# Performance work log

Measured on AMD Instinct MI355X. Metric: run time of the kernel, lower is better.

## Reference

```python
"""Hybrid post-norm (DeepNorm) decoder trunk: DEPTH layers, each
  x <- LN(alpha*x + 0.5*SwiGLU_1(x))                 (macaron half-step FFN)
  x <- LN(alpha*x + Mixer(x))                        (parallel gated token mixers)
  x <- LN(alpha*x + 0.5*SwiGLU_2(x))                 (macaron half-step FFN)
Mixer(x): one combined input projection -> [u | v | q | k | val | gate_A | gate_B]
  branch A: chunked causal spatial gating unit (gMLP), 8 channel groups, 128x128
            lower-triangular position mixing per group inside 128-token chunks
  branch B: differential attention, 8 heads, head dim 64 (value dim 128), rotary,
            learned lambda, per-head RMSNorm scaled by (1 - lambda_init)
  merge:    sigmoid(gate_A)*(h_A W_A) + sigmoid(gate_B)*(h_B W_B), then W_out.
Input x: (BATCH, SEQ, D_MODEL) float32. Output: (BATCH, SEQ, D_MODEL).
"""
import math
import jax, jax.numpy as jnp
from jax import lax

D_MODEL = 1024
BATCH = 2
SEQ = 16384
DEPTH = 4

CHUNK = 128
N_SGU_GROUPS = 8
SGU_WIDTH = D_MODEL
SGU_GROUP = SGU_WIDTH // N_SGU_GROUPS
DIFF_HEAD_DIM = 64
N_DIFF_HEADS = D_MODEL // (2 * DIFF_HEAD_DIM)
DIFF_QK_WIDTH = N_DIFF_HEADS * 2 * DIFF_HEAD_DIM
DIFF_V_WIDTH = N_DIFF_HEADS * 2 * DIFF_HEAD_DIM
Q_BLOCK = 128
ROPE_THETA = 10000.0
N_BRANCH = 2
IN_WIDTH = 2 * SGU_WIDTH + 2 * DIFF_QK_WIDTH + DIFF_V_WIDTH + N_BRANCH * D_MODEL
SPLITS = [SGU_WIDTH, 2 * SGU_WIDTH, 2 * SGU_WIDTH + DIFF_QK_WIDTH,
          2 * SGU_WIDTH + 2 * DIFF_QK_WIDTH,
          2 * SGU_WIDTH + 2 * DIFF_QK_WIDTH + DIFF_V_WIDTH]
D_FF = 2816
ALPHA = (2.0 * DEPTH) ** 0.25
BETA = (8.0 * DEPTH) ** -0.25
LN_EPS = 1e-5


def _lambda_init(layer):
    return 0.8 - 0.6 * math.exp(-0.3 * layer)


def _layernorm(x, g, b):
    xf = x.astype(jnp.float32)
    mu = jnp.mean(xf, axis=-1, keepdims=True)
    var = jnp.mean(jnp.square(xf - mu), axis=-1, keepdims=True)
    y = (xf - mu) * lax.rsqrt(var + LN_EPS)
    return (y * g.astype(jnp.float32) + b.astype(jnp.float32)).astype(x.dtype)


def _rmsnorm(x, g):
    xf = x.astype(jnp.float32)
    y = xf * lax.rsqrt(jnp.mean(jnp.square(xf), axis=-1, keepdims=True) + LN_EPS)
    return (y * g.astype(jnp.float32)).astype(x.dtype)


def _swiglu(x, w1, w3, w2):
    return (jax.nn.silu(x @ w1) * (x @ w3)) @ w2


def _rope(x, cos, sin):
    c = cos[None, :, None, None, :]
    s = sin[None, :, None, None, :]
    xf = x.astype(jnp.float32)
    x1, x2 = jnp.split(xf, 2, axis=-1)
    out = jnp.concatenate([x1 * c - x2 * s, x2 * c + x1 * s], axis=-1)
    return out.astype(x.dtype)


def _chunked_sgu(u, v, g, b, w_s, b_s):
    bsz, seq, _ = v.shape
    v = _layernorm(v, g, b)
    n_chunks = seq // CHUNK
    vb = v.reshape(bsz, n_chunks, CHUNK, N_SGU_GROUPS, SGU_GROUP)
    causal = jnp.tril(jnp.ones((CHUNK, CHUNK), dtype=bool))
    w = jnp.where(causal[None], w_s, jnp.zeros((), w_s.dtype))
    s = jnp.einsum('gtr,bnrgc->bntgc', w, vb) + b_s.T[None, None, :, :, None]
    return u * s.reshape(bsz, seq, SGU_WIDTH).astype(u.dtype)


def _diff_attention(q, k, v, lam):
    bsz, seq = q.shape[:2]
    n_blocks = seq // Q_BLOCK
    qb = q.reshape(bsz, n_blocks, Q_BLOCK, N_DIFF_HEADS, 2, DIFF_HEAD_DIM).swapaxes(0, 1)
    k_pos = jnp.arange(seq)
    scale = DIFF_HEAD_DIM ** -0.5
    neg = jnp.finfo(jnp.float32).min

    def one_block(args):
        q_blk, i = args
        s = jnp.einsum('bqhmd,bkhmd->bhmqk', q_blk, k).astype(jnp.float32) * scale
        q_pos = i * Q_BLOCK + jnp.arange(Q_BLOCK)
        mask = k_pos[None, :] <= q_pos[:, None]
        s = jnp.where(mask, s, neg)
        p = jax.nn.softmax(s, axis=-1)
        a = p[:, :, 0] - lam * p[:, :, 1]
        return jnp.einsum('bhqk,bkhe->bqhe', a.astype(v.dtype), v)

    out = lax.map(one_block, (qb, jnp.arange(n_blocks)))
    return out.swapaxes(0, 1).reshape(bsz, seq, N_DIFF_HEADS, 2 * DIFF_HEAD_DIM)


def _mixer(x, layer, w_in, gate_b, sgu_ln_g, sgu_ln_b, sgu_w, sgu_b, lam, diff_ln_g,
           w_branch, w_out, cos, sin):
    bsz, seq, _ = x.shape
    z = x @ w_in
    u, v, q, k, val, gates = jnp.split(z, SPLITS, axis=-1)
    u = jax.nn.gelu(u, approximate=False)
    v = jax.nn.gelu(v, approximate=False)
    h_a = _chunked_sgu(u, v, sgu_ln_g, sgu_ln_b, sgu_w, sgu_b)
    q = _rope(q.reshape(bsz, seq, N_DIFF_HEADS, 2, DIFF_HEAD_DIM), cos, sin)
    k = _rope(k.reshape(bsz, seq, N_DIFF_HEADS, 2, DIFF_HEAD_DIM), cos, sin)
    val = val.reshape(bsz, seq, N_DIFF_HEADS, 2 * DIFF_HEAD_DIM)
    lam_init = _lambda_init(layer)
    lf = lam.astype(jnp.float32)
    lam_full = (jnp.exp(jnp.sum(lf[0] * lf[1])) - jnp.exp(jnp.sum(lf[2] * lf[3]))
                + lam_init)
    o = _diff_attention(q, k, val, lam_full)
    o = _rmsnorm(o, diff_ln_g) * (1.0 - lam_init)
    h_b = o.reshape(bsz, seq, DIFF_V_WIDTH)
    g = jax.nn.sigmoid(gates.reshape(bsz, seq, N_BRANCH, D_MODEL) + gate_b)
    m = g[:, :, 0] * (h_a @ w_branch[0]) + g[:, :, 1] * (h_b @ w_branch[1])
    return m @ w_out


def setup_inputs(seed: int = 0) -> dict:
    key = jax.random.key(seed)
    ks = jax.random.split(key, 20)
    f32 = jnp.float32
    nrm = lambda k, shape, s: jax.random.normal(k, shape, f32) * s
    x = jax.random.normal(ks[0], (BATCH, SEQ, D_MODEL), f32)
    w_in = nrm(ks[1], (DEPTH, D_MODEL, IN_WIDTH), D_MODEL ** -0.5)
    gate_b = nrm(ks[2], (DEPTH, N_BRANCH, D_MODEL), 0.02)
    sgu_ln_g = 1.0 + nrm(ks[3], (DEPTH, SGU_WIDTH), 0.02)
    sgu_ln_b = nrm(ks[4], (DEPTH, SGU_WIDTH), 0.02)
    sgu_w = nrm(ks[5], (DEPTH, N_SGU_GROUPS, CHUNK, CHUNK), CHUNK ** -0.5)
    sgu_b = 1.0 + nrm(ks[6], (DEPTH, N_SGU_GROUPS, CHUNK), 0.02)
    lam = nrm(ks[7], (DEPTH, 4, DIFF_HEAD_DIM), 0.1)
    diff_ln_g = 1.0 + nrm(ks[8], (DEPTH, 2 * DIFF_HEAD_DIM), 0.02)
    w_branch = jnp.concatenate([
        nrm(ks[9], (DEPTH, 1, SGU_WIDTH, D_MODEL), BETA * SGU_WIDTH ** -0.5),
        nrm(ks[10], (DEPTH, 1, DIFF_V_WIDTH, D_MODEL), BETA * DIFF_V_WIDTH ** -0.5)], axis=1)
    w_out = nrm(ks[11], (DEPTH, D_MODEL, D_MODEL), BETA * D_MODEL ** -0.5)
    ffn_w1 = nrm(ks[12], (DEPTH, 2, D_MODEL, D_FF), D_MODEL ** -0.5)
    ffn_w3 = nrm(ks[13], (DEPTH, 2, D_MODEL, D_FF), D_MODEL ** -0.5)
    ffn_w2 = nrm(ks[14], (DEPTH, 2, D_FF, D_MODEL), BETA * D_FF ** -0.5)
    ln_g = 1.0 + nrm(ks[15], (DEPTH, 3, D_MODEL), 0.02)
    ln_b = nrm(ks[16], (DEPTH, 3, D_MODEL), 0.02)
    return {"x": x, "w_in": w_in, "gate_b": gate_b, "sgu_ln_g": sgu_ln_g,
            "sgu_ln_b": sgu_ln_b, "sgu_w": sgu_w, "sgu_b": sgu_b, "lam": lam,
            "diff_ln_g": diff_ln_g, "w_branch": w_branch, "w_out": w_out,
            "ffn_w1": ffn_w1, "ffn_w3": ffn_w3, "ffn_w2": ffn_w2,
            "ln_g": ln_g, "ln_b": ln_b}


def reference(x, w_in, gate_b, sgu_ln_g, sgu_ln_b, sgu_w, sgu_b, lam, diff_ln_g,
              w_branch, w_out, ffn_w1, ffn_w3, ffn_w2, ln_g, ln_b):
    seq = x.shape[1]
    pos = jnp.arange(seq, dtype=jnp.float32)
    inv_freq = ROPE_THETA ** (-jnp.arange(0, DIFF_HEAD_DIM, 2, dtype=jnp.float32) / DIFF_HEAD_DIM)
    ang = pos[:, None] * inv_freq[None, :]
    cos, sin = jnp.cos(ang), jnp.sin(ang)
    for l in range(DEPTH):
        h = _swiglu(x, ffn_w1[l, 0], ffn_w3[l, 0], ffn_w2[l, 0])
        x = _layernorm(ALPHA * x + 0.5 * h, ln_g[l, 0], ln_b[l, 0])
        h = _mixer(x, l, w_in[l], gate_b[l], sgu_ln_g[l], sgu_ln_b[l], sgu_w[l], sgu_b[l],
                   lam[l], diff_ln_g[l], w_branch[l], w_out[l], cos, sin)
        x = _layernorm(ALPHA * x + h, ln_g[l, 1], ln_b[l, 1])
        h = _swiglu(x, ffn_w1[l, 1], ffn_w3[l, 1], ffn_w2[l, 1])
        x = _layernorm(ALPHA * x + 0.5 * h, ln_g[l, 2], ln_b[l, 2])
    return x
```

## Files before the change

### kernel.hip

```cpp
#include <hip/hip_runtime.h>
#include <hip/hip_cooperative_groups.h>
#include <cstdio>
#include <cstdint>
#include <cmath>
namespace cg = cooperative_groups;

#ifndef MK_COOP
#define MK_COOP 1
#endif

#define LAS __attribute__((address_space(3)))
typedef unsigned short bf16_t;
typedef short bf16x8 __attribute__((ext_vector_type(8)));
typedef short s16x4 __attribute__((ext_vector_type(4)));
typedef float f32x2 __attribute__((ext_vector_type(2)));
typedef float f32x4 __attribute__((ext_vector_type(4)));
typedef float f32x16 __attribute__((ext_vector_type(16)));
typedef unsigned u32x2 __attribute__((ext_vector_type(2)));
typedef unsigned u32x4 __attribute__((ext_vector_type(4)));

constexpr int SEQ = 16384, NB = 2, T = NB * SEQ, D = 1024, FF = 2816, INW = 7168, DEPTH = 4;
constexpr float LN_EPS = 1e-5f;
constexpr float ALPHA = 1.681792830507429f;
constexpr float C2 = 0.125f * 1.4426950408889634f;
// ... 302 lines not shown
        const float* gbp = gate_b + (mode == 2 ? (sec - 5) * 1024 + col0 : 0);
#pragma unroll
        for (int ai = 0; ai < 2; ++ai)
#pragma unroll
            for (int m = 0; m < 4; ++m) { const int row = row0 + ai * HALF + m * 16; bf16_t* rowp = dst + (size_t)row * pitch + col0;
                if (mode == 0) rowp = dst + ((size_t)(((row >> 14) * 8 + tl * 2) * SEQ + (row & (SEQ - 1)))) * 128 + wc * 32 + 8 * fq;
#pragma unroll
                for (int bj = 0; bj < 2; ++bj) { f32x4 v0 = acc[ai][bj][m][0], v1 = acc[ai][bj][m][1];
                    if (mode == 1) { f32x2 a = gelu_pk((f32x2){v0[0], v0[1]}), b = gelu_pk((f32x2){v0[2], v0[3]}), c = gelu_pk((f32x2){v1[0], v1[1]}), d = gelu_pk((f32x2){v1[2], v1[3]});
                        v0 = (f32x4){a.x, a.y, b.x, b.y}; v1 = (f32x4){c.x, c.y, d.x, d.y}; }
                    else if (mode == 2) { v0 = v0 + *(const f32x4*)(gbp + bj * HALF); v1 = v1 + *(const f32x4*)(gbp + bj * HALF + 4);
#pragma unroll
                        for (int i = 0; i < 4; ++i) { v0[i] = sigmoidf_(v0[i]); v1[i] = sigmoidf_(v1[i]); } }
                    u32x4 w; w.x = cvt_pk_bf16(v0[0], v0[1]); w.y = cvt_pk_bf16(v0[2], v0[3]); w.z = cvt_pk_bf16(v1[0], v1[1]); w.w = cvt_pk_bf16(v1[2], v1[3]);
                    *(u32x4*)(rowp + (mode == 0 ? (size_t)bj * SEQ * 128 : (size_t)bj * HALF)) = w; } }
    }
};
}

namespace att {
__device__ __forceinline__ int crow(int r, int hi) { return (r & 3) + 8 * (r >> 2) + 4 * hi; }
__device__ __forceinline__ void glds16(const void* gsrc, unsigned lds_dst) { unsigned keep;
    asm volatile("s_mov_b32 %0, m0\n\ts_mov_b32 m0, %2\n\ts_nop 0\n\tglobal_load_lds_dwordx4 %1, off\n\ts_mov_b32 m0, %0" : "=&s"(keep) : "v"(gsrc), "s"(lds_dst) : "memory"); }
typedef short v4i16_t __attribute__((ext_vector_type(4)));
__device__ __forceinline__ s16x4 vtr(LAS const unsigned char* p) { return __builtin_bit_cast(s16x4, __builtin_amdgcn_ds_read_tr16_b64_v4i16((LAS v4i16_t*)p)); }
#define ATT_MFMA(a, b, c) __builtin_amdgcn_mfma_f32_32x32x16_bf16(a, b, c, 0, 0, 0)
constexpr int STAGE = 32768;
constexpr int NSTAGE = 4;
constexpr int XOFF = 0;
constexpr int XRG = 32 * 136;
constexpr int WSOFF = NSTAGE * STAGE;

__device__ __forceinline__ float fadd_s(float a, float b) { float r = a + b; asm("" : "+v"(r)); return r; }
template <bool SLOW>
__device__ __forceinline__ void stepX(u32x4 (&pw)[4], f32x16& p1, float& l, f32x16& negm, const bf16x8 (&qr)[4], LAS const unsigned char* ka, LAS const unsigned char* kb, int kv0, int qpos, int hi, const bool first, LAS const unsigned char* vb, s16x4 (&vlo)[4], s16x4 (&vhh)[4]) {
    f32x16 p0;
    if (SLOW && first) {
#pragma unroll
        for (int r = 0; r < 16; ++r) negm[r] = 0.f;
    }
    bf16x8 kf[8];
#pragma unroll
    for (int d0 = 0; d0 < 4; ++d0) { LAS const unsigned char* kp = ((d0 & 1) ? kb : ka) + (d0 >> 1) * 512; kf[d0] = *(LAS const bf16x8*)(kp); }
#pragma unroll
    for (int d0 = 0; d0 < 4; ++d0) { LAS const unsigned char* kp = ((d0 & 1) ? kb : ka) + (d0 >> 1) * 512; kf[4 + d0] = *(LAS const bf16x8*)(kp + 4096); }
    __builtin_amdgcn_s_setprio(2);
    p0 = ATT_MFMA(kf[0], qr[0], negm);
#pragma unroll
    for (int d0 = 1; d0 < 4; ++d0) p0 = ATT_MFMA(kf[d0], qr[d0], p0);
    if (!SLOW) __builtin_amdgcn_sched_barrier(0);
    if (SLOW) {
        p1 = ATT_MFMA(kf[4], qr[0], negm);
#pragma unroll
        for (int d0 = 1; d0 < 4; ++d0) p1 = ATT_MFMA(kf[4 + d0], qr[d0], p1);
        __builtin_amdgcn_s_setprio(0);
        __builtin_amdgcn_sched_barrier(0);
    }
    if (SLOW) {
        int dq = qpos - kv0 - 4 * hi; asm volatile("" : "+v"(dq));
#pragma unroll
        for (int r = 0; r < 16; ++r) { const int cr = (r & 3) + 8 * (r >> 2); p0[r] = (cr > dq) ? -INFINITY : p0[r]; p1[r] = (cr + 32 > dq) ? -INFINITY : p1[r]; }
    }
    if (SLOW && first) {
        float rm = fmaxf(p0[0], p1[0]);
#pragma unroll
        for (int r = 1; r < 16; ++r) rm = fmaxf(rm, fmaxf(p0[r], p1[r]));
        rm = fmaxf(rm, __shfl_xor(rm, 32));
#pragma unroll
        for (int r = 0; r < 16; ++r) { p0[r] -= rm; p1[r] -= rm; negm[r] = -rm; }
    }
    float sa = 0.f, sb = 0.f;
    if (!SLOW) {
#pragma unroll
        for (int g = 0; g < 4; ++g) {
            p1 = (g == 0) ? ATT_MFMA(kf[4], qr[0], negm) : ATT_MFMA(kf[4 + g], qr[g], p1);
#pragma unroll
            for (int r = 4 * g; r < 4 * g + 4; r += 2) { p0[r] = __builtin_amdgcn_exp2f(p0[r]); p0[r + 1] = __builtin_amdgcn_exp2f(p0[r + 1]); sa = fadd_s(sa, p0[r]); sb = fadd_s(sb, p0[r + 1]); }
            if (g & 1) { const int w = g >> 1;
#pragma unroll
                for (int k = 0; k < 4; ++k) pw[w][k] = cvtpk_s(p0[8 * w + 2 * k], p0[8 * w + 2 * k + 1]); }
            __builtin_amdgcn_sched_barrier(0);
        }
        l += sa + sb;
        __builtin_amdgcn_s_setprio(0);
    } else {
#pragma unroll
        for (int r = 0; r < 16; r += 2) { p0[r] = __builtin_amdgcn_exp2f(p0[r]); p0[r + 1] = __builtin_amdgcn_exp2f(p0[r + 1]); sa = fadd_s(sa, p0[r]); sb = fadd_s(sb, p0[r + 1]); }
        l += sa + sb;
#pragma unroll
        for (int k = 0; k < 4; ++k) { pw[0][k] = cvtpk_s(p0[2 * k], p0[2 * k + 1]); pw[1][k] = cvtpk_s(p0[8 + 2 * k], p0[8 + 2 * k + 1]); }
    }
#pragma unroll
    for (int j = 0; j < 4; ++j) { vlo[j] = vtr(vb + j * 4096); vhh[j] = vtr(vb + j * 4096 + 512); }
}
__device__ __forceinline__ void stepY(f32x16 (&o)[4], u32x4 (&pw)[4], f32x16& p1, float& l, LAS const unsigned char* vb, const s16x4 (&vlo)[4], const s16x4 (&vhh)[4]) {
    __builtin_amdgcn_sched_barrier(0);
    s16x4 lo[16], hh[16];
#define ATT_VRD(j) do { lo[j] = vtr(vb + ((j) & 3) * 4096 + ((j) >> 2) * 1024); hh[j] = vtr(vb + ((j) & 3) * 4096 + ((j) >> 2) * 1024 + 512); } while (0)
#pragma unroll
    for (int j = 0; j < 4; ++j) { lo[j] = vlo[j]; hh[j] = vhh[j]; }
    float sa = 0.f, sb = 0.f;
#pragma unroll
    for (int j = 0; j < 16; ++j) {
        if (j + 4 < 16) ATT_VRD(j + 4);
        { const bf16x8 vf = (bf16x8){lo[j][0], lo[j][1], lo[j][2], lo[j][3], hh[j][0], hh[j][1], hh[j][2], hh[j][3]};
          o[j & 3] = ATT_MFMA(__builtin_bit_cast(bf16x8, pw[j >> 2]), vf, o[j & 3]); }
        if (j < 8) { p1[2 * j] = __builtin_amdgcn_exp2f(p1[2 * j]); p1[2 * j + 1] = __builtin_amdgcn_exp2f(p1[2 * j + 1]); sa = fadd_s(sa, p1[2 * j]); sb = fadd_s(sb, p1[2 * j + 1]); }
        if (j == 3 || j == 7) { const int w = j >> 2;
#pragma unroll
            for (int k = 0; k < 4; ++k) pw[2 + w][k] = cvtpk_s(p1[8 * w + 2 * k], p1[8 * w + 2 * k + 1]); }
        __builtin_amdgcn_sched_barrier(0);
    }
#undef ATT_VRD
    l += sa + sb;
}

struct Params { const bf16_t* Q; const bf16_t* K; const bf16_t* V; bf16_t* O; const float* g; float lam, oscale; };

template <int GRP>
__device__ __forceinline__ void run_tiles(f32x16 (&o)[4], float& l, const bf16x8 (&qr)[4], LAS unsigned char* lds, const unsigned ldsbase, const bf16_t* ksrc, const bf16_t* vsrc, int wid, int NT, int qa, int qpos, int hi, int kA, int kB, int voff) {
#define ATT_DMA(t, sboff) do { const unsigned sb_ = ldsbase + (unsigned)(sboff); const size_t go_ = (size_t)(t) * 64 * 128; \
        glds16(ksrc + go_, (unsigned)__builtin_amdgcn_readfirstlane(sb_ + wid * 1024)); \
        glds16(ksrc + go_ + 64, (unsigned)__builtin_amdgcn_readfirstlane(sb_ + 8192 + wid * 1024)); \
        glds16(vsrc + go_, (unsigned)__builtin_amdgcn_readfirstlane(sb_ + 16384 + (wid >> 1) * 4096 + (wid & 1) * 2048)); \
        glds16(vsrc + go_ + 16 * 128, (unsigned)__builtin_amdgcn_readfirstlane(sb_ + 16384 + (wid >> 1) * 4096 + (wid & 1) * 2048 + 1024)); } while (0)
#define END_EVEN() asm volatile("s_waitcnt lgkmcnt(0)\n\ts_barrier" ::: "memory")
#define END_ODD4() asm volatile("s_waitcnt vmcnt(4) lgkmcnt(0)\n\ts_barrier" ::: "memory")
#define END_ODD8() asm volatile("s_waitcnt vmcnt(8) lgkmcnt(0)\n\ts_barrier" ::: "memory")
#define END_ODDN(nn) do { if ((nn) >= 2) END_ODD8(); else if ((nn) == 1) END_ODD4(); else END_ODD0(); } while (0)
#define END_ODD0() asm volatile("s_waitcnt vmcnt(0) lgkmcnt(0)\n\ts_barrier" ::: "memory")
#define NXT(s) (((s) == (NSTAGE - 1) * STAGE) ? 0 : (s) + STAGE)
    u32x4 pw[4]; f32x16 negm, p1k; s16x4 vlo[4], vhh[4];
#pragma unroll
    for (int j = 0; j < 4; ++j) { vlo[j] = (s16x4){0, 0, 0, 0}; vhh[j] = (s16x4){0, 0, 0, 0}; }
#pragma unroll
    for (int r = 0; r < 16; ++r) p1k[r] = 0.f;
#pragma unroll
    for (int k = 0; k < 4; ++k) pw[k] = (u32x4){0u, 0u, 0u, 0u};
#define SLOW_X(t, sc) do { const int kv0_ = 64 * (t); if (kv0_ <= qa + 31) stepX<true>(pw, p1k, l, negm, qr, lds + (sc) + kA, lds + (sc) + kB, kv0_, qpos, hi, (t) == 0, lds + (sc) + voff, vlo, vhh); } while (0)
#define SLOW_Y(t, sc) do { if (64 * (t) <= qa + 31) stepY(o, pw, p1k, l, lds + (sc) + voff, vlo, vhh); } while (0)
    int sc = 0;
    if (GRP == 1) END_EVEN();
#define TILE_SLOW(t) do { const int s3_ = (sc == 0) ? (NSTAGE - 1) * STAGE : sc - STAGE; const bool iss_ = ((t) + 3 < NT); const int newer_ = ((t) + 3 < NT ? 1 : 0) + ((t) + 2 < NT ? 1 : 0); \
        if (GRP == 0) { SLOW_X(t, sc); END_EVEN(); if (iss_) ATT_DMA((t) + 3, s3_); SLOW_Y(t, sc); END_ODDN(newer_); } \
        else          { if (iss_) ATT_DMA((t) + 3, s3_); SLOW_X(t, sc); END_ODDN(newer_); SLOW_Y(t, sc); END_EVEN(); } \
        sc = NXT(sc); } while (0)
    TILE_SLOW(0);
    int t = 1;
    for (; t < NT - 3; ++t) {
        const int s3 = (sc == 0) ? (NSTAGE - 1) * STAGE : sc - STAGE;
        if (GRP == 0) { stepX<false>(pw, p1k, l, negm, qr, lds + sc + kA, lds + sc + kB, 64 * t, qpos, hi, false, lds + sc + voff, vlo, vhh); END_EVEN(); ATT_DMA(t + 3, s3); stepY(o, pw, p1k, l, lds + sc + voff, vlo, vhh); END_ODD8(); }
        else          { ATT_DMA(t + 3, s3); stepX<false>(pw, p1k, l, negm, qr, lds + sc + kA, lds + sc + kB, 64 * t, qpos, hi, false, lds + sc + voff, vlo, vhh); END_ODD8(); stepY(o, pw, p1k, l, lds + sc + voff, vlo, vhh); END_EVEN(); }
        sc = NXT(sc);
    }
    for (; t < NT; ++t) TILE_SLOW(t);
#undef TILE_SLOW
    if (GRP == 0) END_EVEN();
#undef SLOW_X
#undef SLOW_Y
}

__device__ __forceinline__ void unit(int b, int h, int qb, const Params& P, LAS unsigned char* lds, const int tid) {
    const int lane = tid & 63, r32 = lane & 31, hi = lane >> 5; const int wid = __builtin_amdgcn_readfirstlane(tid >> 6);
    const int rg = wid >> 1, mp = wid & 1;
    const size_t rowbase = (size_t)b * SEQ; const int q0 = qb * 128, NT = 2 * qb + 2, qa = q0 + 32 * rg, qpos = qa + r32;
    const unsigned ldsbase = (unsigned)(uintptr_t)lds;
    const size_t hbase = (size_t)(b * 8 + h) * SEQ;
    const bf16_t* ksrc = P.K + (hbase + 8 * wid + (lane & 7)) * 128 + (((lane >> 3) ^ (wid & 3)) * 8);
    const bf16_t* vsrc = P.V + (hbase + 32 * (wid & 1) + (lane >> 2)) * 128 + (wid >> 1) * 32 + (lane & 3) * 8;
#define ATT_WAITBAR() asm volatile("s_waitcnt vmcnt(0) lgkmcnt(0)\n\ts_barrier" ::: "memory")
    ATT_DMA(0, 0); ATT_DMA(1, STAGE); if (NT > 2) ATT_DMA(2, 2 * STAGE);
    bf16x8 qr[4];
    { const bf16_t* Qp = P.Q + (rowbase + qpos) * 2048 + h * 128 + mp * 64 + 8 * hi;
#pragma unroll
      for (int d0 = 0; d0 < 4; ++d0) qr[d0] = *(const bf16x8*)(Qp + 16 * d0); }
    f32x16 o[4];
#pragma unroll
    for (int d = 0; d < 4; ++d)
#pragma unroll
        for (int r = 0; r < 16; ++r) o[d][r] = 0.f;
    float l = 0.f;
    LAS float* wsf = (LAS float*)(lds + WSOFF) + wid * 64;
    const int kg = r32 >> 3, kbase0 = mp * 8192 + kg * 1024 + ((hi ^ (kg & 1)) * 128) + (r32 & 7) * 16;
    const int kA = kbase0 + 256 * (kg >> 1), kB = kbase0 + 256 * (1 - (kg >> 1));
    const int voff = 16384 + ((lane >> 4) & 1) * 32 + (lane & 3) * 8 + (4 * hi + ((lane & 15) >> 2)) * 64;
// ... 23 lines not shown
#pragma unroll
        for (int r = 0; r < 16; ++r)
#pragma unroll
            for (int d = 0; d < 4; ++d) { LAS float* xp = X + crow(r, 0) * 136 + (d >> 1) * 68 + (d & 1) * 32; *xp = o[d][r] - P.lam * (*xp); }
        asm volatile("s_waitcnt lgkmcnt(0)" ::: "memory");
        int lane_e = r32_e + 32 * hi_e; const int row = lane_e >> 1, half = lane_e & 1;
        LAS const f32x4* rp = (LAS const f32x4*)(XB + row * 136 + half * 68);
        f32x4 v4[16]; float ss = 0.f;
#pragma unroll
        for (int k = 0; k < 16; ++k) { v4[k] = rp[k]; ss += (v4[k].x * v4[k].x + v4[k].y * v4[k].y) + (v4[k].z * v4[k].z + v4[k].w * v4[k].w); }
        ss += __shfl_xor(ss, 1);
        const float rs = __builtin_amdgcn_rsqf(ss * (1.0f / 128.0f) + LN_EPS) * P.oscale;
        bf16_t* op = P.O + (rowbase + qa + row) * 2048 + h * 128 + half * 64; const float* gp = P.g + half * 64;
#pragma unroll
        for (int k = 0; k < 8; ++k) { const f32x4 g0 = *(const f32x4*)(gp + 8 * k) * rs, g1 = *(const f32x4*)(gp + 8 * k + 4) * rs; const f32x4 a0 = v4[2 * k] * g0, a1 = v4[2 * k + 1] * g1;
            u32x4 w; w.x = cvt_pk_bf16(a0.x, a0.y); w.y = cvt_pk_bf16(a0.z, a0.w); w.z = cvt_pk_bf16(a1.x, a1.y); w.w = cvt_pk_bf16(a1.z, a1.w);
            *(u32x4*)(op + 8 * k) = w; }
    }
    ATT_WAITBAR();
#undef ATT_DMA
#undef END_EVEN
#undef END_ODD4
#undef END_ODD8
#undef END_ODDN
#undef END_ODD0
#undef NXT
}
}

struct Args { const float* in[16]; float* out; unsigned char* ws; float invf[32]; float lam_init[4]; int ph_lo, ph_hi, coop, pad; };

struct Ctx { int tid, lane, wave, gw, NGW; LAS unsigned char* lds; };

struct TrItem { const float* W; bf16_t* dst; int ldw, k0, n0, pitch, drow0, dcol0; };
__device__ __forceinline__ void tr_load(const TrItem& t, float (&wv)[32], int lane) {
#pragma unroll
    for (int i = 0; i < 32; ++i) { const int kk = 2 * i + (lane >> 5); wv[i] = t.W[(size_t)(t.k0 + kk) * t.ldw + t.n0 + (lane & 31)]; }
}
__device__ __forceinline__ void tr_store(const TrItem& t, const float (&wv)[32], LAS float* scr, int lane) {
#pragma unroll
    for (int i = 0; i < 32; ++i) { const int kk = 2 * i + (lane >> 5); scr[kk * 33 + (lane & 31)] = wv[i]; }
    asm volatile("s_waitcnt lgkmcnt(0)" ::: "memory");
    const int c = lane & 7;
#pragma unroll
    for (int j = 0; j < 4; ++j) { const int n = (lane >> 3) + 8 * j; const LAS float* s = scr + (8 * c) * 33 + n;
        u32x4 o; o.x = cvt_pk_bf16(s[0 * 33], s[1 * 33]); o.y = cvt_pk_bf16(s[2 * 33], s[3 * 33]); o.z = cvt_pk_bf16(s[4 * 33], s[5 * 33]); o.w = cvt_pk_bf16(s[6 * 33], s[7 * 33]);
        *(u32x4*)(t.dst + (size_t)(t.drow0 + n) * t.pitch + t.dcol0 + 8 * c) = o; }
    asm volatile("s_waitcnt lgkmcnt(0)" ::: "memory");
}
__device__ __forceinline__ TrItem ffn_item(const Args& a, int l, int f, int it) {
    const size_t wo = (size_t)(l * 2 + f) * D * FF; TrItem t;
    if (it < 2816) { const int r = it < 1408 ? it : it - 1408; const int kb = r / 88, nb = r % 88, n0 = 32 * nb;
        t.W = (it < 1408 ? a.in[11] : a.in[12]) + wo; t.ldw = FF; t.k0 = 64 * kb; t.n0 = n0; t.dst = (bf16_t*)(a.ws + WS_WUP); t.pitch = D; t.drow0 = (n0 >> 7) * 256 + (n0 & 127) + (it < 1408 ? 0 : 128); t.dcol0 = 64 * kb; }
    else { const int r = it - 2816, kb = r >> 5, nb = r & 31; t.W = a.in[13] + wo; t.ldw = D; t.k0 = 64 * kb; t.n0 = 32 * nb; t.dst = (bf16_t*)(a.ws + WS_W2); t.pitch = FF; t.drow0 = 32 * nb; t.dcol0 = 64 * kb; }
    return t;
}
__device__ __forceinline__ TrItem mixer_item(const Args& a, int l, int it) {
    TrItem t;
    if (it < 3584) { const int kb = it / 224, nb = it % 224, n0 = 32 * nb; int dr = n0;
        if (n0 >= 2048 && n0 < 4096) { const int w = n0 & 255; dr = (n0 & ~255) + ((w >> 5) & 1) * 128 + (w >> 6) * 32; }
        t.W = a.in[1] + (size_t)l * D * INW; t.ldw = INW; t.k0 = 64 * kb; t.n0 = n0; t.dst = (bf16_t*)(a.ws + WS_WIN); t.pitch = D; t.drow0 = dr; t.dcol0 = 64 * kb; }
    else if (it < 4608) { const int r = it - 3584, br = r >> 9, q = r & 511, kb = q >> 5, nb = q & 31;
        t.W = a.in[9] + (size_t)l * 2 * D * D + (size_t)br * D * D; t.ldw = D; t.k0 = 64 * kb; t.n0 = 32 * nb; t.dst = (bf16_t*)(a.ws + WS_WBR); t.pitch = 2048; t.drow0 = 32 * nb; t.dcol0 = br * 1024 + 64 * kb; }
    else { const int q = it - 4608, kb = q >> 5, nb = q & 31; t.W = a.in[10] + (size_t)l * D * D; t.ldw = D; t.k0 = 64 * kb; t.n0 = 32 * nb; t.dst = (bf16_t*)(a.ws + WS_WOUT); t.pitch = D; t.drow0 = 32 * nb; t.dcol0 = 64 * kb; }
    return t;
}
__device__ __forceinline__ void conv_ffn(const Ctx& C, const Args& a, int l, int f) {
    LAS float* scr = (LAS float*)(C.lds + C.wave * 8448);
    int it = C.gw; if (it >= 4224) return;
    TrItem cur = ffn_item(a, l, f, it); float wv[32]; tr_load(cur, wv, C.lane);
    for (;;) {
        const int nx = it + C.NGW; const bool more = nx < 4224;
        TrItem nxt = cur; float wn[32];
        if (more) { nxt = ffn_item(a, l, f, nx); tr_load(nxt, wn, C.lane); }
        tr_store(cur, wv, scr, C.lane);
        if (!more) break;
        cur = nxt; it = nx;
#pragma unroll
        for (int i = 0; i < 32; ++i) wv[i] = wn[i];
    }
}
__device__ __forceinline__ void conv_mixer(const Ctx& C, const Args& a, int l) {
    LAS float* scr = (LAS float*)(C.lds + C.wave * 8448);
    { int it = C.gw;
      if (it < 5120) {
        TrItem cur = mixer_item(a, l, it); float wv[32]; tr_load(cur, wv, C.lane);
        for (;;) {
            const int nx = it + C.NGW; const bool more = nx < 5120;
            TrItem nxt = cur; float wn[32];
            if (more) { nxt = mixer_item(a, l, nx); tr_load(nxt, wn, C.lane); }
            tr_store(cur, wv, scr, C.lane);
            if (!more) break;
            cur = nxt; it = nx;
#pragma unroll
            for (int i = 0; i < 32; ++i) wv[i] = wn[i];
        }
      } }
    const float* sw = a.in[5] + (size_t)l * 8 * 128 * 128; bf16_t* SW = (bf16_t*)(a.ws + WS_SGUW);
    for (int i = C.gw * 64 + C.lane; i < 8 * 128 * 128 / 2; i += C.NGW * 64) { const int e = 2 * i, r = e & 127, t = (e >> 7) & 127;
        const f32x2 v = *(const f32x2*)(sw + e); *(unsigned*)(SW + e) = cvt_pk_bf16(r <= t ? v.x : 0.f, (r + 1) <= t ? v.y : 0.f); }
}
__device__ __forceinline__ void ln_rows(const Ctx& C, float* y, bf16_t* xb, const float* g, const float* b, f32x2* stats, const bool write_f32) {
    f32x4 gg[4], bb[4];
#pragma unroll
    for (int j = 0; j < 4; ++j) { gg[j] = ((const f32x4*)g)[C.lane + 64 * j]; bb[j] = ((const f32x4*)b)[C.lane + 64 * j]; }
    for (int m = C.gw; m < T; m += C.NGW) {
        f32x4* row = (f32x4*)(y + (size_t)m * D) + C.lane; f32x4 v[4]; float s = 0.f;
#pragma unroll
        for (int j = 0; j < 4; ++j) { v[j] = row[64 * j]; s += (v[j].x + v[j].y) + (v[j].z + v[j].w); }
        const float mean = wave_sum(s) * (1.f / D); float s2 = 0.f;
#pragma unroll
        for (int j = 0; j < 4; ++j) { v[j] = v[j] - mean; s2 += (v[j].x * v[j].x + v[j].y * v[j].y) + (v[j].z * v[j].z + v[j].w * v[j].w); }
        const float rstd = 1.f / sqrtf(wave_sum(s2) * (1.f / D) + LN_EPS);
        if (C.lane == 0) stats[m] = (f32x2){mean, rstd};
        u32x2* o8 = (u32x2*)(xb + (size_t)m * D) + C.lane;
#pragma unroll
        for (int j = 0; j < 4; ++j) { const f32x4 o = v[j] * rstd * gg[j] + bb[j]; if (write_f32) row[64 * j] = o; u32x2 w; w.x = cvt_pk_bf16(o.x, o.y); w.y = cvt_pk_bf16(o.z, o.w); o8[64 * j] = w; }
    }
}
__device__ __forceinline__ void prologue(const Ctx& C, const Args& a) {
    const float* x = a.in[0]; bf16_t* xb = (bf16_t*)(a.ws + WS_XB);
    for (int m0 = C.gw; m0 < T; m0 += 4 * C.NGW) {
        f32x4 v[4][4];
#pragma unroll
        for (int q = 0; q < 4; ++q) { const int m = m0 + q * C.NGW; if (m < T) { const f32x4* row = (const f32x4*)(x + (size_t)m * D) + C.lane;
#pragma unroll
            for (int j = 0; j < 4; ++j) v[q][j] = row[64 * j]; } }
#pragma unroll
        for (int q = 0; q < 4; ++q) { const int m = m0 + q * C.NGW; if (m < T) { u32x2* o8 = (u32x2*)(xb + (size_t)m * D) + C.lane;
#pragma unroll
            for (int j = 0; j < 4; ++j) { u32x2 w; w.x = cvt_pk_bf16(v[q][j].x, v[q][j].y); w.y = cvt_pk_bf16(v[q][j].z, v[q][j].w); o8[64 * j] = w; } } }
    }
    float* rope = (float*)(a.ws + WS_ROPE);
    for (int i = C.gw * 64 + C.lane; i < SEQ * 32; i += C.NGW * 64) { const int pos = i >> 5, j = i & 31;
        const float ang = __fmul_rn((float)pos, a.invf[j]); const double ad = (double)ang;
        const double n = __builtin_rint(ad * 0.15915494309189535); const double r = (ad - n * 6.283185307179586) - n * 2.4492935982947064e-16; const double r2 = r * r;
        double sn = 1.0, cs = 1.0;
#pragma unroll
        for (int k = 13; k >= 1; --k) { sn = 1.0 - r2 * (1.0 / (double)((2 * k) * (2 * k + 1))) * sn; cs = 1.0 - r2 * (1.0 / (double)((2 * k - 1) * (2 * k))) * cs; }
        sn *= r;
        rope[(size_t)pos * 64 + j] = (float)cs; rope[(size_t)pos * 64 + 32 + j] = (float)sn; }
    conv_ffn(C, a, 0, 0);
}
__device__ __forceinline__ void sgu_chunk(const Ctx& C, const Args& a, int l, int n) {
    LAS unsigned char* lds = C.lds; LAS f32x2* stats = (LAS f32x2*)lds; LAS unsigned char* vimg = lds + 1024;
    const bf16_t* VB = (const bf16_t*)(a.ws + WS_V); bf16_t* HC = (bf16_t*)(a.ws + WS_HCAT); const bf16_t* SW = (const bf16_t*)(a.ws + WS_SGUW);
    const float* gam = a.in[3] + l * D; const float* bet = a.in[4] + l * D; const float* sb = a.in[6] + l * 1024;
    const size_t R0 = (size_t)n * 128; const int lane = C.lane, wid = C.wave, r32 = lane & 31, hi = lane >> 5;
    for (int rr = 0; rr < 16; ++rr) { const int r = wid * 16 + rr; const u32x4* p = (const u32x4*)(VB + (R0 + r) * D); const u32x4 a0 = p[lane], a1 = p[64 + lane];
        float s = 0.f, s2 = 0.f;
#pragma unroll
        for (int k = 0; k < 4; ++k) { const float x0 = bf_lo(a0[k]), x1 = bf_hi(a0[k]), x2 = bf_lo(a1[k]), x3 = bf_hi(a1[k]); s += (x0 + x1) + (x2 + x3); s2 += (x0 * x0 + x1 * x1) + (x2 * x2 + x3 * x3); }
        s = wave_sum(s); s2 = wave_sum(s2); const float mean = s * (1.f / D); const float var = fmaxf(s2 * (1.f / D) - mean * mean, 0.f);
        if (lane == 0) stats[r] = (f32x2){mean, 1.f / sqrtf(var + LN_EPS)}; }
    __syncthreads();
    const int tb = wid >> 1, ch = wid & 1;
    const int voff = ((lane >> 4) & 1) * 32 + (lane & 3) * 8 + (4 * hi + ((lane & 15) >> 2)) * 64;
    for (int g = 0; g < 8; ++g) {
#pragma unroll
        for (int j = 0; j < 4; ++j) { const int p = C.tid + 512 * j, r = p >> 4, c8 = (p & 15) * 8; const f32x2 st = stats[r];
            const u32x4 w = *(const u32x4*)(VB + (R0 + r) * D + g * 128 + c8); const f32x4 g0 = *(const f32x4*)(gam + g * 128 + c8), g1 = *(const f32x4*)(gam + g * 128 + c8 + 4);
            const f32x4 b0 = *(const f32x4*)(bet + g * 128 + c8), b1 = *(const f32x4*)(bet + g * 128 + c8 + 4);
            u32x4 o; o.x = cvt_pk_bf16((bf_lo(w.x) - st.x) * st.y * g0[0] + b0[0], (bf_hi(w.x) - st.x) * st.y * g0[1] + b0[1]);
            o.y = cvt_pk_bf16((bf_lo(w.y) - st.x) * st.y * g0[2] + b0[2], (bf_hi(w.y) - st.x) * st.y * g0[3] + b0[3]);
            o.z = cvt_pk_bf16((bf_lo(w.z) - st.x) * st.y * g1[0] + b1[0], (bf_hi(w.z) - st.x) * st.y * g1[1] + b1[1]);
// ... 118 lines not shown
                pg8::EpiResid E{raw ? a.in[0] : a.out, a.out, 0.5f, raw ? nullptr : (const f32x2*)(ws + WS_STATS), a.in[14] + (raw ? 0 : pli) * D, a.in[15] + (raw ? 0 : pli) * D};
                pg8::gemm_phase<pg8::EpiResid>(C.lds, g, S, E, C.tid);
            } else if (s == 2 || s == 7 || s == 10) {
                const int li = (s == 2) ? 0 : (s == 7) ? 1 : 2;
                ln_rows(C, a.out, XB, a.in[14] + (l * 3 + li) * D, a.in[15] + (l * 3 + li) * D, (f32x2*)(ws + WS_STATS), l == DEPTH - 1 && s == 10);
                if (s == 2) conv_mixer(C, a, l); else if (s == 7) conv_ffn(C, a, l, 1); else if (l + 1 < DEPTH) conv_ffn(C, a, l + 1, 0);
            } else if (s == 3) {
                pg8::Gemm g{XB, (const bf16_t*)(ws + WS_WIN), T, INW, D}; pg8::StaticOrder S; S.init(T, INW, G, bx);
                pg8::EpiInProj E{(bf16_t*)(ws + WS_HCAT), (bf16_t*)(ws + WS_V), (bf16_t*)(ws + WS_K), (bf16_t*)(ws + WS_VAL), (bf16_t*)(ws + WS_GA), (bf16_t*)(ws + WS_GB), a.in[2] + l * 2 * D, (const float*)(ws + WS_ROPE)};
                pg8::gemm_phase<pg8::EpiInProj>(C.lds, g, S, E, C.tid);
            } else if (s == 4) {
                const float* lf = a.in[7] + l * 256;
                const float s1 = wave_sum(lf[C.lane] * lf[64 + C.lane]), s2 = wave_sum(lf[128 + C.lane] * lf[192 + C.lane]);
                const float li = a.lam_init[l];
                att::Params P{(const bf16_t*)(ws + WS_HCAT) + 1024, (const bf16_t*)(ws + WS_K), (const bf16_t*)(ws + WS_VAL), (bf16_t*)(ws + WS_HCAT) + 1024, a.in[8] + l * 128, expf(s1) - expf(s2) + li, 1.0f - li};
                const int niter = (G == 256) ? 8 : (2048 + G - 1) / G;
                for (int i = 0; i < niter; ++i) {
                    int bh, qb;
                    if (G == 256) { const int base = 32 * ((i >> 1) & 1) + (vcu & 31); bh = 2 * (vcu >> 5) + (i >> 2); qb = (i & 1) ? base : 127 - base; }
                    else { const int u = bx + i * G; if (u >= 2048) break; bh = u >> 7; qb = 127 - (u & 127); }
                    att::unit(bh >> 3, bh & 7, qb, P, C.lds, C.tid);
                }
                for (int n = bx; n < 256; n += G) sgu_chunk(C, a, l, n);
            } else if (s == 5) {
                pg8::Gemm g{(const bf16_t*)(ws + WS_HCAT), (const bf16_t*)(ws + WS_WBR), T, D, 2 * D}; pg8::StaticOrder S; S.init(T, D, G, bx);
                pg8::EpiMerge E{(const bf16_t*)(ws + WS_GA), (const bf16_t*)(ws + WS_GB), (bf16_t*)(ws + WS_V)};
                pg8::gemm_phase<pg8::EpiMerge>(C.lds, g, S, E, C.tid);
            } else {
                pg8::Gemm g{(const bf16_t*)(ws + WS_V), (const bf16_t*)(ws + WS_WOUT), T, D, D}; pg8::StaticOrder S; S.init(T, D, G, bx);
                pg8::EpiResid E{a.out, a.out, 1.0f, (const f32x2*)(ws + WS_STATS), a.in[14] + (l * 3) * D, a.in[15] + (l * 3) * D};
                pg8::gemm_phase<pg8::EpiResid>(C.lds, g, S, E, C.tid);
            }
        }
        if (ph + 1 < a.ph_hi) { if (a.coop) { if (a.coop == 2) cg::this_grid().sync(); else xcd_barrier(gbar); } }
    }
}

constexpr int LDS_BYTES = 135168;

extern "C" void kernel_launch(void* const* d_in, const int* in_sizes, int n_in, void* d_out, int out_size, void* d_ws, size_t ws_size, hipStream_t stream) {
    static int grid = 0;
    if (grid == 0) {
        if (n_in != 16 || out_size != T * D || ws_size < WS_END) { fprintf(stderr, "kernel_launch: unexpected shapes (n_in %d out %d ws %zu need %zu)\n", n_in, out_size, ws_size, (size_t)WS_END); grid = -1; return; }
        int dev = 0, cus = 0, per_cu = 0;
        hipGetDevice(&dev); hipDeviceGetAttribute(&cus, hipDeviceAttributeMultiprocessorCount, dev);
        if (hipFuncSetAttribute((const void*)mk_fwd, hipFuncAttributeMaxDynamicSharedMemorySize, LDS_BYTES) != hipSuccess) { fprintf(stderr, "kernel_launch: hipFuncSetAttribute failed\n"); grid = -1; return; }
        if (hipOccupancyMaxActiveBlocksPerMultiprocessor(&per_cu, (const void*)mk_fwd, 512, LDS_BYTES) != hipSuccess || per_cu < 1) per_cu = 1;
        (void)hipGetLastError();
        grid = cus * per_cu;
    }
    if (grid < 0) return;
    (void)hipMemsetAsync(d_ws, 0, 16384, stream);
    Args a{};
    for (int i = 0; i < 16; ++i) a.in[i] = (const float*)d_in[i];
    a.out = (float*)d_out; a.ws = (unsigned char*)d_ws;
    for (int j = 0; j < 32; ++j) a.invf[j] = (float)pow(10000.0, -(double)j / 32.0);
    for (int l = 0; l < DEPTH; ++l) a.lam_init[l] = (float)(0.8 - 0.6 * exp(-0.3 * (double)l));
#if MK_COOP
    a.ph_lo = 0; a.ph_hi = NPH; a.coop = 1;
    void* args[] = {&a};
    hipError_t e = hipLaunchCooperativeKernel((const void*)mk_fwd, dim3(grid), dim3(512), args, LDS_BYTES, stream);
    if (e != hipSuccess) fprintf(stderr, "cooperative launch failed: %s (grid %d)\n", hipGetErrorString(e), grid);
#else
    a.coop = 0;
    for (int ph = 0; ph < NPH; ++ph) { a.ph_lo = ph; a.ph_hi = ph + 1; hipLaunchKernelGGL(mk_fwd, dim3(grid), dim3(512), LDS_BYTES, stream, a); }
#endif
}
// ... 1 lines not shown
```

Measured before the change: 14.97 ms.

## Interleave attention K/V DMA into compute steps and simplify weight conversion loops

In the attention inner loop, each of the four global-to-LDS DMA issues for the next K/V tile is now spread across the MFMA/exp steps of stepX or stepY instead of being issued as one burst. The aim is to hide the issue latency behind compute. Separately, the software-pipelined weight transpose and convert loops and the unrolled prologue cast are replaced with simpler one-item-at-a-time loops, which gives up some memory-level parallelism there. The grid barrier also changes so the first phase uses a cooperative-groups grid sync and later phases use the custom XCD barrier, where before the choice depended on the coop mode.

```diff
diff --git a/kernel.hip b/kernel.hip
--- a/kernel.hip
+++ b/kernel.hip
@@ -358,8 +358,14 @@
 constexpr int WSOFF = NSTAGE * STAGE;
 
 __device__ __forceinline__ float fadd_s(float a, float b) { float r = a + b; asm("" : "+v"(r)); return r; }
+struct DmaT { const bf16_t* k; const bf16_t* v; unsigned dk, dv; bool on; };
+__device__ __forceinline__ void dma_piece(const DmaT& d, int i) {
+    if (!d.on) return;
+    if (i == 0) glds16(d.k, (unsigned)__builtin_amdgcn_readfirstlane(d.dk)); else if (i == 1) glds16(d.k + 64, (unsigned)__builtin_amdgcn_readfirstlane(d.dk + 8192));
+    else if (i == 2) glds16(d.v, (unsigned)__builtin_amdgcn_readfirstlane(d.dv)); else glds16(d.v + 16 * 128, (unsigned)__builtin_amdgcn_readfirstlane(d.dv + 1024));
+}
 template <bool SLOW>
-__device__ __forceinline__ void stepX(u32x4 (&pw)[4], f32x16& p1, float& l, f32x16& negm, const bf16x8 (&qr)[4], LAS const unsigned char* ka, LAS const unsigned char* kb, int kv0, int qpos, int hi, const bool first, LAS const unsigned char* vb, s16x4 (&vlo)[4], s16x4 (&vhh)[4]) {
+__device__ __forceinline__ void stepX(u32x4 (&pw)[4], f32x16& p1, float& l, f32x16& negm, const bf16x8 (&qr)[4], LAS const unsigned char* ka, LAS const unsigned char* kb, int kv0, int qpos, int hi, const bool first, LAS const unsigned char* vb, s16x4 (&vlo)[4], s16x4 (&vhh)[4], const DmaT& dma) {
     f32x16 p0;
     if (SLOW && first) {
 #pragma unroll
@@ -405,6 +411,7 @@
             if (g & 1) { const int w = g >> 1;
 #pragma unroll
                 for (int k = 0; k < 4; ++k) pw[w][k] = cvtpk_s(p0[8 * w + 2 * k], p0[8 * w + 2 * k + 1]); }
+            dma_piece(dma, g);
             __builtin_amdgcn_sched_barrier(0);
         }
         l += sa + sb;
@@ -419,7 +426,7 @@
 #pragma unroll
     for (int j = 0; j < 4; ++j) { vlo[j] = vtr(vb + j * 4096); vhh[j] = vtr(vb + j * 4096 + 512); }
 }
-__device__ __forceinline__ void stepY(f32x16 (&o)[4], u32x4 (&pw)[4], f32x16& p1, float& l, LAS const unsigned char* vb, const s16x4 (&vlo)[4], const s16x4 (&vhh)[4]) {
+__device__ __forceinline__ void stepY(f32x16 (&o)[4], u32x4 (&pw)[4], f32x16& p1, float& l, LAS const unsigned char* vb, const s16x4 (&vlo)[4], const s16x4 (&vhh)[4], const DmaT& dma) {
     __builtin_amdgcn_sched_barrier(0);
     s16x4 lo[16], hh[16];
 #define ATT_VRD(j) do { lo[j] = vtr(vb + ((j) & 3) * 4096 + ((j) >> 2) * 1024); hh[j] = vtr(vb + ((j) & 3) * 4096 + ((j) >> 2) * 1024 + 512); } while (0)
@@ -435,6 +442,7 @@
         if (j == 3 || j == 7) { const int w = j >> 2;
 #pragma unroll
             for (int k = 0; k < 4; ++k) pw[2 + w][k] = cvtpk_s(p1[8 * w + 2 * k], p1[8 * w + 2 * k + 1]); }
+        if (j >= 8 && (j & 1) == 0) dma_piece(dma, (j - 8) >> 1);
         __builtin_amdgcn_sched_barrier(0);
     }
 #undef ATT_VRD
@@ -456,15 +464,15 @@
 #define END_ODDN(nn) do { if ((nn) >= 2) END_ODD8(); else if ((nn) == 1) END_ODD4(); else END_ODD0(); } while (0)
 #define END_ODD0() asm volatile("s_waitcnt vmcnt(0) lgkmcnt(0)\n\ts_barrier" ::: "memory")
 #define NXT(s) (((s) == (NSTAGE - 1) * STAGE) ? 0 : (s) + STAGE)
-    u32x4 pw[4]; f32x16 negm, p1k; s16x4 vlo[4], vhh[4];
+    u32x4 pw[4]; f32x16 negm, p1k; s16x4 vlo[4], vhh[4]; DmaT dma_off; dma_off.k = ksrc; dma_off.v = vsrc; dma_off.dk = 0u; dma_off.dv = 0u; dma_off.on = false;
 #pragma unroll
     for (int j = 0; j < 4; ++j) { vlo[j] = (s16x4){0, 0, 0, 0}; vhh[j] = (s16x4){0, 0, 0, 0}; }
 #pragma unroll
     for (int r = 0; r < 16; ++r) p1k[r] = 0.f;
 #pragma unroll
     for (int k = 0; k < 4; ++k) pw[k] = (u32x4){0u, 0u, 0u, 0u};
-#define SLOW_X(t, sc) do { const int kv0_ = 64 * (t); if (kv0_ <= qa + 31) stepX<true>(pw, p1k, l, negm, qr, lds + (sc) + kA, lds + (sc) + kB, kv0_, qpos, hi, (t) == 0, lds + (sc) + voff, vlo, vhh); } while (0)
-#define SLOW_Y(t, sc) do { if (64 * (t) <= qa + 31) stepY(o, pw, p1k, l, lds + (sc) + voff, vlo, vhh); } while (0)
+#define SLOW_X(t, sc) do { const int kv0_ = 64 * (t); if (kv0_ <= qa + 31) stepX<true>(pw, p1k, l, negm, qr, lds + (sc) + kA, lds + (sc) + kB, kv0_, qpos, hi, (t) == 0, lds + (sc) + voff, vlo, vhh, dma_off); } while (0)
+#define SLOW_Y(t, sc) do { if (64 * (t) <= qa + 31) stepY(o, pw, p1k, l, lds + (sc) + voff, vlo, vhh, dma_off); } while (0)
     int sc = 0;
     if (GRP == 1) END_EVEN();
 #define TILE_SLOW(t) do { const int s3_ = (sc == 0) ? (NSTAGE - 1) * STAGE : sc - STAGE; const bool iss_ = ((t) + 3 < NT); const int newer_ = ((t) + 3 < NT ? 1 : 0) + ((t) + 2 < NT ? 1 : 0); \
@@ -475,8 +483,9 @@
     int t = 1;
     for (; t < NT - 3; ++t) {
         const int s3 = (sc == 0) ? (NSTAGE - 1) * STAGE : sc - STAGE;
-        if (GRP == 0) { stepX<false>(pw, p1k, l, negm, qr, lds + sc + kA, lds + sc + kB, 64 * t, qpos, hi, false, lds + sc + voff, vlo, vhh); END_EVEN(); ATT_DMA(t + 3, s3); stepY(o, pw, p1k, l, lds + sc + voff, vlo, vhh); END_ODD8(); }
-        else          { ATT_DMA(t + 3, s3); stepX<false>(pw, p1k, l, negm, qr, lds + sc + kA, lds + sc + kB, 64 * t, qpos, hi, false, lds + sc + voff, vlo, vhh); END_ODD8(); stepY(o, pw, p1k, l, lds + sc + voff, vlo, vhh); END_EVEN(); }
+        DmaT dma; { const size_t go_ = (size_t)(t + 3) * 64 * 128; dma.k = ksrc + go_; dma.v = vsrc + go_; dma.dk = ldsbase + (unsigned)s3 + wid * 1024; dma.dv = ldsbase + (unsigned)s3 + 16384 + (wid >> 1) * 4096 + (wid & 1) * 2048; dma.on = true; }
+        if (GRP == 0) { stepX<false>(pw, p1k, l, negm, qr, lds + sc + kA, lds + sc + kB, 64 * t, qpos, hi, false, lds + sc + voff, vlo, vhh, dma_off); END_EVEN(); stepY(o, pw, p1k, l, lds + sc + voff, vlo, vhh, dma); END_ODD8(); }
+        else          { stepX<false>(pw, p1k, l, negm, qr, lds + sc + kA, lds + sc + kB, 64 * t, qpos, hi, false, lds + sc + voff, vlo, vhh, dma); END_ODD8(); stepY(o, pw, p1k, l, lds + sc + voff, vlo, vhh, dma_off); END_EVEN(); }
         sc = NXT(sc);
     }
     for (; t < NT; ++t) TILE_SLOW(t);
@@ -566,12 +575,10 @@
 
 struct Ctx { int tid, lane, wave, gw, NGW; LAS unsigned char* lds; };
 
-struct TrItem { const float* W; bf16_t* dst; int ldw, k0, n0, pitch, drow0, dcol0; };
-__device__ __forceinline__ void tr_load(const TrItem& t, float (&wv)[32], int lane) {
-#pragma unroll
-    for (int i = 0; i < 32; ++i) { const int kk = 2 * i + (lane >> 5); wv[i] = t.W[(size_t)(t.k0 + kk) * t.ldw + t.n0 + (lane & 31)]; }
-}
-__device__ __forceinline__ void tr_store(const TrItem& t, const float (&wv)[32], LAS float* scr, int lane) {
+__device__ __forceinline__ void tr_item(const float* W, int ldw, int k0, int n0, bf16_t* dst, int pitch, int drow0, int dcol0, LAS float* scr, int lane) {
+    float wv[32];
+#pragma unroll
+    for (int i = 0; i < 32; ++i) { const int kk = 2 * i + (lane >> 5); wv[i] = W[(size_t)(k0 + kk) * ldw + n0 + (lane & 31)]; }
 #pragma unroll
     for (int i = 0; i < 32; ++i) { const int kk = 2 * i + (lane >> 5); scr[kk * 33 + (lane & 31)] = wv[i]; }
     asm volatile("s_waitcnt lgkmcnt(0)" ::: "memory");
@@ -579,57 +586,31 @@
 #pragma unroll
     for (int j = 0; j < 4; ++j) { const int n = (lane >> 3) + 8 * j; const LAS float* s = scr + (8 * c) * 33 + n;
         u32x4 o; o.x = cvt_pk_bf16(s[0 * 33], s[1 * 33]); o.y = cvt_pk_bf16(s[2 * 33], s[3 * 33]); o.z = cvt_pk_bf16(s[4 * 33], s[5 * 33]); o.w = cvt_pk_bf16(s[6 * 33], s[7 * 33]);
-        *(u32x4*)(t.dst + (size_t)(t.drow0 + n) * t.pitch + t.dcol0 + 8 * c) = o; }
+        *(u32x4*)(dst + (size_t)(drow0 + n) * pitch + dcol0 + 8 * c) = o; }
     asm volatile("s_waitcnt lgkmcnt(0)" ::: "memory");
-}
-__device__ __forceinline__ TrItem ffn_item(const Args& a, int l, int f, int it) {
-    const size_t wo = (size_t)(l * 2 + f) * D * FF; TrItem t;
-    if (it < 2816) { const int r = it < 1408 ? it : it - 1408; const int kb = r / 88, nb = r % 88, n0 = 32 * nb;
-        t.W = (it < 1408 ? a.in[11] : a.in[12]) + wo; t.ldw = FF; t.k0 = 64 * kb; t.n0 = n0; t.dst = (bf16_t*)(a.ws + WS_WUP); t.pitch = D; t.drow0 = (n0 >> 7) * 256 + (n0 & 127) + (it < 1408 ? 0 : 128); t.dcol0 = 64 * kb; }
-    else { const int r = it - 2816, kb = r >> 5, nb = r & 31; t.W = a.in[13] + wo; t.ldw = D; t.k0 = 64 * kb; t.n0 = 32 * nb; t.dst = (bf16_t*)(a.ws + WS_W2); t.pitch = FF; t.drow0 = 32 * nb; t.dcol0 = 64 * kb; }
-    return t;
-}
-__device__ __forceinline__ TrItem mixer_item(const Args& a, int l, int it) {
-    TrItem t;
-    if (it < 3584) { const int kb = it / 224, nb = it % 224, n0 = 32 * nb; int dr = n0;
-        if (n0 >= 2048 && n0 < 4096) { const int w = n0 & 255; dr = (n0 & ~255) + ((w >> 5) & 1) * 128 + (w >> 6) * 32; }
-        t.W = a.in[1] + (size_t)l * D * INW; t.ldw = INW; t.k0 = 64 * kb; t.n0 = n0; t.dst = (bf16_t*)(a.ws + WS_WIN); t.pitch = D; t.drow0 = dr; t.dcol0 = 64 * kb; }
-    else if (it < 4608) { const int r = it - 3584, br = r >> 9, q = r & 511, kb = q >> 5, nb = q & 31;
-        t.W = a.in[9] + (size_t)l * 2 * D * D + (size_t)br * D * D; t.ldw = D; t.k0 = 64 * kb; t.n0 = 32 * nb; t.dst = (bf16_t*)(a.ws + WS_WBR); t.pitch = 2048; t.drow0 = 32 * nb; t.dcol0 = br * 1024 + 64 * kb; }
-    else { const int q = it - 4608, kb = q >> 5, nb = q & 31; t.W = a.in[10] + (size_t)l * D * D; t.ldw = D; t.k0 = 64 * kb; t.n0 = 32 * nb; t.dst = (bf16_t*)(a.ws + WS_WOUT); t.pitch = D; t.drow0 = 32 * nb; t.dcol0 = 64 * kb; }
-    return t;
 }
 __device__ __forceinline__ void conv_ffn(const Ctx& C, const Args& a, int l, int f) {
     LAS float* scr = (LAS float*)(C.lds + C.wave * 8448);
-    int it = C.gw; if (it >= 4224) return;
-    TrItem cur = ffn_item(a, l, f, it); float wv[32]; tr_load(cur, wv, C.lane);
-    for (;;) {
-        const int nx = it + C.NGW; const bool more = nx < 4224;
-        TrItem nxt = cur; float wn[32];
-        if (more) { nxt = ffn_item(a, l, f, nx); tr_load(nxt, wn, C.lane); }
-        tr_store(cur, wv, scr, C.lane);
-        if (!more) break;
-        cur = nxt; it = nx;
-#pragma unroll
-        for (int i = 0; i < 32; ++i) wv[i] = wn[i];
+    const size_t wo = (size_t)(l * 2 + f) * D * FF;
+    const float* w1 = a.in[11] + wo; const float* w3 = a.in[12] + wo; const float* w2 = a.in[13] + wo;
+    bf16_t* WUP = (bf16_t*)(a.ws + WS_WUP); bf16_t* W2 = (bf16_t*)(a.ws + WS_W2);
+    for (int it = C.gw; it < 4224; it += C.NGW) {
+        if (it < 2816) { const int r = it < 1408 ? it : it - 1408; const int kb = r / 88, nb = r % 88, n0 = 32 * nb;
+            tr_item(it < 1408 ? w1 : w3, FF, 64 * kb, n0, WUP, D, (n0 >> 7) * 256 + (n0 & 127) + (it < 1408 ? 0 : 128), 64 * kb, scr, C.lane); }
+        else { const int r = it - 2816, kb = r >> 5, nb = r & 31; tr_item(w2, D, 64 * kb, 32 * nb, W2, FF, 32 * nb, 64 * kb, scr, C.lane); }
     }
 }
 __device__ __forceinline__ void conv_mixer(const Ctx& C, const Args& a, int l) {
     LAS float* scr = (LAS float*)(C.lds + C.wave * 8448);
-    { int it = C.gw;
-      if (it < 5120) {
-        TrItem cur = mixer_item(a, l, it); float wv[32]; tr_load(cur, wv, C.lane);
-        for (;;) {
-            const int nx = it + C.NGW; const bool more = nx < 5120;
-            TrItem nxt = cur; float wn[32];
-            if (more) { nxt = mixer_item(a, l, nx); tr_load(nxt, wn, C.lane); }
-            tr_store(cur, wv, scr, C.lane);
-            if (!more) break;
-            cur = nxt; it = nx;
-#pragma unroll
-            for (int i = 0; i < 32; ++i) wv[i] = wn[i];
-        }
-      } }
+    const float* win = a.in[1] + (size_t)l * D * INW; const float* wbr = a.in[9] + (size_t)l * 2 * D * D; const float* wout = a.in[10] + (size_t)l * D * D;
+    bf16_t* WIN = (bf16_t*)(a.ws + WS_WIN); bf16_t* WBR = (bf16_t*)(a.ws + WS_WBR); bf16_t* WOUT = (bf16_t*)(a.ws + WS_WOUT);
+    for (int it = C.gw; it < 5120; it += C.NGW) {
+        if (it < 3584) { const int kb = it / 224, nb = it % 224, n0 = 32 * nb; int dr = n0;
+            if (n0 >= 2048 && n0 < 4096) { const int w = n0 & 255; dr = (n0 & ~255) + ((w >> 5) & 1) * 128 + (w >> 6) * 32; }
+            tr_item(win, INW, 64 * kb, n0, WIN, D, dr, 64 * kb, scr, C.lane); }
+        else if (it < 4608) { const int r = it - 3584, br = r >> 9, q = r & 511, kb = q >> 5, nb = q & 31; tr_item(wbr + (size_t)br * D * D, D, 64 * kb, 32 * nb, WBR, 2048, 32 * nb, br * 1024 + 64 * kb, scr, C.lane); }
+        else { const int q = it - 4608, kb = q >> 5, nb = q & 31; tr_item(wout, D, 64 * kb, 32 * nb, WOUT, D, 32 * nb, 64 * kb, scr, C.lane); }
+    }
     const float* sw = a.in[5] + (size_t)l * 8 * 128 * 128; bf16_t* SW = (bf16_t*)(a.ws + WS_SGUW);
     for (int i = C.gw * 64 + C.lane; i < 8 * 128 * 128 / 2; i += C.NGW * 64) { const int e = 2 * i, r = e & 127, t = (e >> 7) & 127;
         const f32x2 v = *(const f32x2*)(sw + e); *(unsigned*)(SW + e) = cvt_pk_bf16(r <= t ? v.x : 0.f, (r + 1) <= t ? v.y : 0.f); }
@@ -654,17 +635,9 @@
 }
 __device__ __forceinline__ void prologue(const Ctx& C, const Args& a) {
     const float* x = a.in[0]; bf16_t* xb = (bf16_t*)(a.ws + WS_XB);
-    for (int m0 = C.gw; m0 < T; m0 += 4 * C.NGW) {
-        f32x4 v[4][4];
-#pragma unroll
-        for (int q = 0; q < 4; ++q) { const int m = m0 + q * C.NGW; if (m < T) { const f32x4* row = (const f32x4*)(x + (size_t)m * D) + C.lane;
-#pragma unroll
-            for (int j = 0; j < 4; ++j) v[q][j] = row[64 * j]; } }
-#pragma unroll
-        for (int q = 0; q < 4; ++q) { const int m = m0 + q * C.NGW; if (m < T) { u32x2* o8 = (u32x2*)(xb + (size_t)m * D) + C.lane;
-#pragma unroll
-            for (int j = 0; j < 4; ++j) { u32x2 w; w.x = cvt_pk_bf16(v[q][j].x, v[q][j].y); w.y = cvt_pk_bf16(v[q][j].z, v[q][j].w); o8[64 * j] = w; } } }
-    }
+    for (int m = C.gw; m < T; m += C.NGW) { const f32x4* row = (const f32x4*)(x + (size_t)m * D) + C.lane; u32x2* o8 = (u32x2*)(xb + (size_t)m * D) + C.lane;
+#pragma unroll
+        for (int j = 0; j < 4; ++j) { const f32x4 v = row[64 * j]; u32x2 w; w.x = cvt_pk_bf16(v.x, v.y); w.y = cvt_pk_bf16(v.z, v.w); o8[64 * j] = w; } }
     float* rope = (float*)(a.ws + WS_ROPE);
     for (int i = C.gw * 64 + C.lane; i < SEQ * 32; i += C.NGW * 64) { const int pos = i >> 5, j = i & 31;
         const float ang = __fmul_rn((float)pos, a.invf[j]); const double ad = (double)ang;
@@ -849,7 +822,7 @@
                 pg8::gemm_phase<pg8::EpiResid>(C.lds, g, S, E, C.tid);
             }
         }
-        if (ph + 1 < a.ph_hi) { if (a.coop) { if (a.coop == 2) cg::this_grid().sync(); else xcd_barrier(gbar); } }
+        if (ph + 1 < a.ph_hi) { if (a.coop) { if (ph == a.ph_lo) cg::this_grid().sync(); else xcd_barrier(gbar); } }
     }
 }
 
```

After: 14.74 ms. No clear change (-1.5%).
